# Kernel tuning notes

Measured on AMD Instinct MI355X. Metric: run time of the kernel, lower is better.

Reference implementation:

```python
"""One inference step (DEPTH layers) of a hybrid causal decoder trunk serving a prompt group and a sample group.

Layer (pre-RMSNorm, plain residual adds):
  xn = rmsnorm(h)
  one combined input projection xn @ w_in -> [GLU pair for mixer A (2*C_A) | u,v for mixer B (2*C_B) | branch gates (2*D_MODEL)]
  mixer A (Conformer conv module): GLU -> causal depthwise conv (width 31) -> LayerNorm over channels -> swish -> pointwise C_A->D_MODEL
  mixer B (chunked gMLP spatial gating): gelu -> u, v halves; u * (W_s[h] LN(v) + b[h]) over 128-position chunks, W_s lower-triangular per head group; -> pointwise C_B->D_MODEL
  merge: sigmoid(gate_A) * y_A + sigmoid(gate_B) * y_B, then one output projection D_MODEL->D_MODEL
  h = h + merge
  channel mixer (ConvFFN): up-projection to [a | b] (2*D_FF), causal depthwise conv (width 3) on a, gelu(conv(a)) * b, down-projection
  h = h + ffn
Final RMSNorm.

Inputs:
  x_prompt        (BATCH, SEQ, D_MODEL)            positions 0..SEQ-1
  x_sample        (DEC_BATCH, DEC_SEQ, D_MODEL)    positions PAST_LEN..PAST_LEN+DEC_SEQ-1
  state_conv_a    (DEPTH, DEC_BATCH, CONV_A_W-1, C_A)   last 30 GLU rows (mixer A conv input)
  state_ffn_conv  (DEPTH, DEC_BATCH, CONV_F_W-1, D_FF)  last 2 up-projected gate rows (ConvFFN conv input)
  weights with leading DEPTH axis (final norm gain: (D_MODEL,))
Outputs (tuple):
  y_prompt              (BATCH, SEQ, D_MODEL)
  y_sample              (DEC_BATCH, DEC_SEQ, D_MODEL)
  new_conv_a_prompt     (DEPTH, BATCH, CONV_A_W-1, C_A)
  new_conv_a_sample     (DEPTH, DEC_BATCH, CONV_A_W-1, C_A)
  new_chunk_v_sample    (DEPTH, DEC_BATCH, DEC_SEQ, C_B)   normalised v rows of the chunk opened at PAST_LEN
  new_ffn_conv_prompt   (DEPTH, BATCH, CONV_F_W-1, D_FF)
  new_ffn_conv_sample   (DEPTH, DEC_BATCH, CONV_F_W-1, D_FF)
"""
import jax, jax.numpy as jnp
from jax import lax

D_MODEL = 1024
BATCH = 8
SEQ = 2048
DEPTH = 1
DEC_BATCH = 128
DEC_SEQ = 4

C_A = D_MODEL
C_B = D_MODEL
CONV_A_W = 31
CHUNK = 128
H_B = 8
HD_B = C_B // H_B
D_FF = ((8 * D_MODEL // 3 + 127) // 128) * 128
CONV_F_W = 3
EPS = 1e-6
N_IN = 2 * C_A + 2 * C_B + 2 * D_MODEL


def _rmsnorm(x, g):
    xf = x.astype(jnp.float32)
    y = xf * lax.rsqrt(jnp.mean(xf * xf, axis=-1, keepdims=True) + EPS)
    return (y * g.astype(jnp.float32)).astype(x.dtype)


def _layernorm(x, g, b):
    xf = x.astype(jnp.float32)
    mu = jnp.mean(xf, axis=-1, keepdims=True)
    xc = xf - mu
    var = jnp.mean(xc * xc, axis=-1, keepdims=True)
    y = xc * lax.rsqrt(var + EPS) * g.astype(jnp.float32) + b.astype(jnp.float32)
    return y.astype(x.dtype)


def _causal_dwconv(x_full, w, b):
    c = x_full.shape[-1]
    out = lax.conv_general_dilated(
        x_full, w[:, None, :].astype(x_full.dtype), window_strides=(1,), padding='VALID',
        dimension_numbers=('NWC', 'WIO', 'NWC'), feature_group_count=c)
    return out + b.astype(out.dtype)


def _chunk_spatial_mix(v, w_s, b_s):
    n, t, c = v.shape
    L = min(t, CHUNK)
    t_pad = -(-t // L) * L
    if t_pad != t:
        v = jnp.pad(v, ((0, 0), (0, t_pad - t), (0, 0)))
    nc = t_pad // L
    vh = v.reshape(n, nc, L, H_B, HD_B)
    mask = jnp.tril(jnp.ones((L, L), dtype=bool))
    w = jnp.where(mask[None], w_s[:, :L, :L], 0.0).astype(v.dtype)
    bias = jnp.transpose(b_s[:, :L])[None, None, :, :, None].astype(v.dtype)
    s = jnp.einsum('hts,ncshd->ncthd', w, vh) + bias
    return s.reshape(n, t_pad, c)[:, :t]


def _token_mixers(xn, conv_prev, w_in, dw_a, b_dw_a, ln_a_g, ln_a_b, w_a_out,
                  ln_b_g, ln_b_b, w_s, b_s, w_b_out, w_out):
    proj = xn @ w_in.astype(xn.dtype)
    pa, pb, pg = jnp.split(proj, [2 * C_A, 2 * C_A + 2 * C_B], axis=-1)
    a_val, a_gate = jnp.split(pa, 2, axis=-1)
    glu = a_val * jax.nn.sigmoid(a_gate)
    glu_full = jnp.concatenate([conv_prev.astype(glu.dtype), glu], axis=1)
    conv_new = glu_full[:, -(CONV_A_W - 1):]
    ca = _causal_dwconv(glu_full, dw_a, b_dw_a)
    y_a = jax.nn.silu(_layernorm(ca, ln_a_g, ln_a_b)) @ w_a_out.astype(xn.dtype)
    z = jax.nn.gelu(pb, approximate=False)
    u, v = jnp.split(z, 2, axis=-1)
    v_n = _layernorm(v, ln_b_g, ln_b_b)
    y_b = (u * _chunk_spatial_mix(v_n, w_s, b_s)) @ w_b_out.astype(xn.dtype)
    g_a, g_b = jnp.split(jax.nn.sigmoid(pg), 2, axis=-1)
    out = (g_a * y_a + g_b * y_b) @ w_out.astype(xn.dtype)
    return out, conv_new, v_n


def _conv_ffn(xn, ffn_prev, w_up, dw_f, b_dw_f, w_down):
    h = xn @ w_up.astype(xn.dtype)
    a, b = jnp.split(h, 2, axis=-1)
    a_full = jnp.concatenate([ffn_prev.astype(a.dtype), a], axis=1)
    ffn_new = a_full[:, -(CONV_F_W - 1):]
    ac = _causal_dwconv(a_full, dw_f, b_dw_f)
    return (jax.nn.gelu(ac, approximate=False) * b) @ w_down.astype(xn.dtype), ffn_new


def setup_inputs(seed: int = 0) -> dict:
    key = jax.random.key(seed)
    ks = jax.random.split(key, 24)
    f32 = jnp.float32
    nrm = lambda k, shape, s: jax.random.normal(k, shape, f32) * s
    return {
        "x_prompt": nrm(ks[0], (BATCH, SEQ, D_MODEL), 1.0),
        "x_sample": nrm(ks[1], (DEC_BATCH, DEC_SEQ, D_MODEL), 1.0),
        "state_conv_a": nrm(ks[2], (DEPTH, DEC_BATCH, CONV_A_W - 1, C_A), 0.5),
        "state_ffn_conv": nrm(ks[3], (DEPTH, DEC_BATCH, CONV_F_W - 1, D_FF), 1.0),
        "g_mix": 1.0 + nrm(ks[4], (DEPTH, D_MODEL), 0.02),
        "w_in": nrm(ks[5], (DEPTH, D_MODEL, N_IN), D_MODEL ** -0.5),
        "dw_a": nrm(ks[6], (DEPTH, CONV_A_W, C_A), CONV_A_W ** -0.5),
        "b_dw_a": nrm(ks[7], (DEPTH, C_A), 0.01),
        "ln_a_g": 1.0 + nrm(ks[8], (DEPTH, C_A), 0.02),
        "ln_a_b": nrm(ks[9], (DEPTH, C_A), 0.01),
        "w_a_out": nrm(ks[10], (DEPTH, C_A, D_MODEL), C_A ** -0.5),
        "ln_b_g": 1.0 + nrm(ks[11], (DEPTH, C_B), 0.02),
        "ln_b_b": nrm(ks[12], (DEPTH, C_B), 0.01),
        "w_s": nrm(ks[13], (DEPTH, H_B, CHUNK, CHUNK), CHUNK ** -0.5),
        "b_s": 1.0 + nrm(ks[14], (DEPTH, H_B, CHUNK), 0.01),
        "w_b_out": nrm(ks[15], (DEPTH, C_B, D_MODEL), C_B ** -0.5),
        "w_out": nrm(ks[16], (DEPTH, D_MODEL, D_MODEL), D_MODEL ** -0.5),
        "g_ffn": 1.0 + nrm(ks[17], (DEPTH, D_MODEL), 0.02),
        "w_up": nrm(ks[18], (DEPTH, D_MODEL, 2 * D_FF), D_MODEL ** -0.5),
        "dw_f": nrm(ks[19], (DEPTH, CONV_F_W, D_FF), CONV_F_W ** -0.5),
        "b_dw_f": nrm(ks[20], (DEPTH, D_FF), 0.01),
        "w_down": nrm(ks[21], (DEPTH, D_FF, D_MODEL), D_FF ** -0.5),
        "g_final": 1.0 + nrm(ks[22], (D_MODEL,), 0.02),
    }


def reference(x_prompt, x_sample, state_conv_a, state_ffn_conv, g_mix, w_in, dw_a, b_dw_a,
              ln_a_g, ln_a_b, w_a_out, ln_b_g, ln_b_b, w_s, b_s, w_b_out, w_out,
              g_ffn, w_up, dw_f, b_dw_f, w_down, g_final):
    hp, hs = x_prompt, x_sample
    nb = x_prompt.shape[0]
    conv_p_list, conv_s_list, v_s_list, ffn_p_list, ffn_s_list = [], [], [], [], []
    for l in range(DEPTH):
        mix_w = (w_in[l], dw_a[l], b_dw_a[l], ln_a_g[l], ln_a_b[l], w_a_out[l],
                 ln_b_g[l], ln_b_b[l], w_s[l], b_s[l], w_b_out[l], w_out[l])
        ffn_w = (w_up[l], dw_f[l], b_dw_f[l], w_down[l])
        zero_conv = jnp.zeros((nb, CONV_A_W - 1, C_A), hp.dtype)
        zero_ffn = jnp.zeros((nb, CONV_F_W - 1, D_FF), hp.dtype)
        mp, conv_p, _ = _token_mixers(_rmsnorm(hp, g_mix[l]), zero_conv, *mix_w)
        hp = hp + mp
        fp, ffn_p = _conv_ffn(_rmsnorm(hp, g_ffn[l]), zero_ffn, *ffn_w)
        hp = hp + fp
        ms, conv_s, v_s = _token_mixers(_rmsnorm(hs, g_mix[l]), state_conv_a[l], *mix_w)
        hs = hs + ms
        fs, ffn_s = _conv_ffn(_rmsnorm(hs, g_ffn[l]), state_ffn_conv[l], *ffn_w)
        hs = hs + fs
        conv_p_list.append(conv_p)
        conv_s_list.append(conv_s)
        v_s_list.append(v_s)
        ffn_p_list.append(ffn_p)
        ffn_s_list.append(ffn_s)
    y_prompt = _rmsnorm(hp, g_final)
    y_sample = _rmsnorm(hs, g_final)
    new_conv_a_prompt = jnp.stack(conv_p_list, axis=0)
    new_conv_a_sample = jnp.stack(conv_s_list, axis=0)
    new_chunk_v_sample = jnp.stack(v_s_list, axis=0)
    new_ffn_conv_prompt = jnp.stack(ffn_p_list, axis=0)
    new_ffn_conv_sample = jnp.stack(ffn_s_list, axis=0)
    return (y_prompt, y_sample, new_conv_a_prompt, new_conv_a_sample, new_chunk_v_sample,
            new_ffn_conv_prompt, new_ffn_conv_sample)
```

## Files before the change

### kernel.hip

```cpp
#include <hip/hip_runtime.h>
#include <hip/hip_cooperative_groups.h>
#include <cstdio>
#include <cstdint>
namespace cg = cooperative_groups;
namespace pg8 {
#define PG8_LAS __attribute__((address_space(3)))
typedef unsigned short bf16_t;
typedef short bf16x8 __attribute__((ext_vector_type(8)));
typedef float f32x4 __attribute__((ext_vector_type(4)));
typedef unsigned u32x4 __attribute__((ext_vector_type(4)));
constexpr int BM = 256, BK = 64, HALF = 128, HTB = HALF * BK * 2  , STAGE_BYTES = 8 * HTB, NXCD = 8, WGM = 8;

__host__ __device__ __forceinline__ int lds_byte(int r, int c) { const int st = (r >> 4) * 2 + (c >> 5), rr = r & 15, cc = c & 31, ob = rr * 64 + cc * 2; return st * 1024 + (ob ^ (((ob >> 9) & 1) << 5)); }
__host__ __device__ __forceinline__ void stage_rc(int b, int& R, int& C) { const int st = b / 1024, sb = b % 1024, swz = sb ^ (((sb >> 9) & 1) << 5); R = (st >> 1) * 16 + swz / 64; C = (st & 1) * 32 + (swz % 64) / 2; }
__host__ __device__ __forceinline__ int perm32(int rho) { const int n = rho >> 4, i = rho & 15; return 8 * (i >> 2) + 4 * n + (i & 3); }

struct Unit { int pm, pn; };
struct Gemm { const bf16_t* A; const bf16_t* Bt; int M, N, K, lda; };

struct StaticOrder {
    int nM, nN, nwg, G, c;
    __host__ __device__ void init(int M, int N, int G_, int c_) { nM = M / BM; nN = N / BM; nwg = nM * nN; G = G_; c = c_; }
    __host__ __device__ bool next(int i, Unit& u) const {
        const long L = (long)i * G + c; if (L >= nwg) return false;
// ... 10 lines not shown
__device__ __forceinline__ f32x2 gelu_pk(f32x2 v) {
    const f32x2 av = __builtin_elementwise_abs(v), d = av * 0.2316418882f + 1.0f;
    f32x2 t; t.x = __builtin_amdgcn_rcpf(d.x); t.y = __builtin_amdgcn_rcpf(d.y);
    f32x2 q = t * 0.5307027145f + (-0.7265760135f); q = q * t + 0.7107068705f; q = q * t + (-0.142248368f); q = q * t + 0.127414796f; q = q * t;
    const f32x2 s = (v * v) * (-0.72134752044f);
    f32x2 e; e.x = __builtin_amdgcn_exp2f(s.x); e.y = __builtin_amdgcn_exp2f(s.y);
    const f32x2 m = v * (q * e), r = v - m;
    f32x2 o; o.x = v.x < 0.f ? m.x : r.x; o.y = v.y < 0.f ? m.y : r.y; return o;
}
typedef unsigned u32x2 __attribute__((ext_vector_type(2)));
__device__ __forceinline__ float sigm(float x) { return __builtin_amdgcn_rcpf(1.0f + __builtin_amdgcn_exp2f(x * -1.44269504089f)); }
__device__ __forceinline__ float bf_lo(unsigned u) { return __uint_as_float(u << 16); }
__device__ __forceinline__ float bf_hi(unsigned u) { return __uint_as_float(u & 0xffff0000u); }

struct EpiG1 {
    static constexpr bool PERM = true, AFTER_DRAIN = false;
    bf16_t* GLU; bf16_t* UV; bf16_t* GG;
    __device__ __forceinline__ void operator()(const f32x4 (&acc)[2][2][4][2], const Unit& u, int wr, int wc, int fr, int fq) const {
        const int row0 = u.pm * BM + wr * 64 + fr;
        if (u.pn < 8) {
            const int col = u.pn * 128 + wc * 32 + 8 * fq;
#pragma unroll
            for (int ai = 0; ai < 2; ++ai)
#pragma unroll
                for (int m = 0; m < 4; ++m) {
                    const f32x4 v0 = acc[ai][0][m][0], v1 = acc[ai][0][m][1], g0 = acc[ai][1][m][0], g1 = acc[ai][1][m][1];
                    u32x4 w; w.x = cvt_pk_bf16(v0[0] * sigm(g0[0]), v0[1] * sigm(g0[1])); w.y = cvt_pk_bf16(v0[2] * sigm(g0[2]), v0[3] * sigm(g0[3]));
                    w.z = cvt_pk_bf16(v1[0] * sigm(g1[0]), v1[1] * sigm(g1[1])); w.w = cvt_pk_bf16(v1[2] * sigm(g1[2]), v1[3] * sigm(g1[3]));
                    *(u32x4*)(GLU + (size_t)(row0 + ai * HALF + m * 16) * 1024 + col) = w; }
        } else {
            const bool isg = u.pn < 16;
            bf16_t* base = isg ? UV : GG;
            const int col0 = (isg ? (u.pn - 8) : (u.pn - 16)) * BM + wc * 32 + 8 * fq;
#pragma unroll
            for (int ai = 0; ai < 2; ++ai)
#pragma unroll
                for (int m = 0; m < 4; ++m) { bf16_t* rowp = base + (size_t)(row0 + ai * HALF + m * 16) * 2048 + col0;
#pragma unroll
                    for (int bj = 0; bj < 2; ++bj) { f32x4 v0 = acc[ai][bj][m][0], v1 = acc[ai][bj][m][1];
                        if (isg) { f32x2 a = gelu_pk((f32x2){v0[0], v0[1]}), b = gelu_pk((f32x2){v0[2], v0[3]}), c = gelu_pk((f32x2){v1[0], v1[1]}), d = gelu_pk((f32x2){v1[2], v1[3]});
                            v0 = (f32x4){a.x, a.y, b.x, b.y}; v1 = (f32x4){c.x, c.y, d.x, d.y}; }
                        else { v0 = (f32x4){sigm(v0[0]), sigm(v0[1]), sigm(v0[2]), sigm(v0[3])}; v1 = (f32x4){sigm(v1[0]), sigm(v1[1]), sigm(v1[2]), sigm(v1[3])}; }
                        u32x4 w; w.x = cvt_pk_bf16(v0[0], v0[1]); w.y = cvt_pk_bf16(v0[2], v0[3]); w.z = cvt_pk_bf16(v1[0], v1[1]); w.w = cvt_pk_bf16(v1[2], v1[3]);
                        *(u32x4*)(rowp + bj * HALF) = w; } }
        }
    }
};
template <int MODE> struct EpiMerge {
    static constexpr bool PERM = true, AFTER_DRAIN = false;
    bf16_t* MG; const bf16_t* GG;
    __device__ __forceinline__ void operator()(const f32x4 (&acc)[2][2][4][2], const Unit& u, int wr, int wc, int fr, int fq) const {
        const int row0 = u.pm * BM + wr * 64 + fr, col0 = u.pn * BM + wc * 32 + 8 * fq;
#pragma unroll
        for (int ai = 0; ai < 2; ++ai)
#pragma unroll
            for (int m = 0; m < 4; ++m) { const size_t row = (size_t)(row0 + ai * HALF + m * 16);
#pragma unroll
                for (int bj = 0; bj < 2; ++bj) { const int col = col0 + bj * HALF;
                    const u32x4 g = *(const u32x4*)(GG + row * 2048 + MODE * 1024 + col);
                    f32x4 v0 = acc[ai][bj][m][0], v1 = acc[ai][bj][m][1];
                    v0 = v0 * (f32x4){bf_lo(g.x), bf_hi(g.x), bf_lo(g.y), bf_hi(g.y)}; v1 = v1 * (f32x4){bf_lo(g.z), bf_hi(g.z), bf_lo(g.w), bf_hi(g.w)};
                    if (MODE == 1) { const u32x4 p = *(const u32x4*)(MG + row * 1024 + col);
                        v0 = v0 + (f32x4){bf_lo(p.x), bf_hi(p.x), bf_lo(p.y), bf_hi(p.y)}; v1 = v1 + (f32x4){bf_lo(p.z), bf_hi(p.z), bf_lo(p.w), bf_hi(p.w)}; }
                    u32x4 w; w.x = cvt_pk_bf16(v0[0], v0[1]); w.y = cvt_pk_bf16(v0[2], v0[3]); w.z = cvt_pk_bf16(v1[0], v1[1]); w.w = cvt_pk_bf16(v1[2], v1[3]);
                    *(u32x4*)(MG + row * 1024 + col) = w; }
                asm volatile("" ::: "memory"); }
    }
};
template <bool RB16> struct EpiRes {
    static constexpr bool PERM = false, AFTER_DRAIN = false;
    const float* R; const bf16_t* RB; float* Y; bf16_t* YB; float* ss;
    __device__ __forceinline__ void operator()(const f32x4 (&acc)[2][2][4][2], const Unit& u, int wr, int wc, int fr, int fq) const {
        const int row0 = u.pm * BM + wr * 64 + fr, col0 = u.pn * BM + wc * 32 + 4 * fq;
#pragma unroll
        for (int ai = 0; ai < 2; ++ai)
#pragma unroll
            for (int m = 0; m < 4; ++m) { const size_t row = (size_t)(row0 + ai * HALF + m * 16); float s = 0.f;
#pragma unroll
                for (int bj = 0; bj < 2; ++bj)
#pragma unroll
                    for (int n = 0; n < 2; ++n) { const size_t off = row * 1024 + col0 + bj * HALF + n * 16;
                        f32x4 h;
                        if (RB16) { const u32x2 p = *(const u32x2*)(RB + off); h = (f32x4){bf_lo(p.x), bf_hi(p.x), bf_lo(p.y), bf_hi(p.y)} + acc[ai][bj][m][n]; *(f32x4*)(Y + off) = h; }
                        else { h = *(const f32x4*)(R + off) + acc[ai][bj][m][n]; u32x2 w; w.x = cvt_pk_bf16(h[0], h[1]); w.y = cvt_pk_bf16(h[2], h[3]); *(u32x2*)(YB + off) = w; }
                        s += (h[0] * h[0] + h[1] * h[1]) + (h[2] * h[2] + h[3] * h[3]); }
                s += __shfl_xor(s, 16); s += __shfl_xor(s, 32);
                if (fq == 0) atomicAdd(ss + row, s);
                asm volatile("" ::: "memory"); }
    }
};
struct EpiUpFused {
    static constexpr bool PERM = true, AFTER_DRAIN = false;
    bf16_t* ACT; const float* ss; const float* dwf; const float* bdw; const float* stf; float* sideLast; float* sideFirst; float* out_fs;
    __device__ __forceinline__ void operator()(const f32x4 (&acc)[2][2][4][2], const Unit& u, int wr, int wc, int fr, int fq) const {
        constexpr int DFF_ = 2816, MP_ = 16384;
        const int cch = u.pn * 128 + wc * 32 + 8 * fq;
        const int lane = fq * 16 + fr, src1 = (lane & 48) | ((fr - 1) & 15), src2 = (lane & 48) | ((fr - 2) & 15);
        f32x4 w0[2], w1[2], w2[2], bs[2];
#pragma unroll
        for (int n = 0; n < 2; ++n) { w0[n] = *(const f32x4*)(dwf + cch + 4 * n); w1[n] = *(const f32x4*)(dwf + DFF_ + cch + 4 * n); w2[n] = *(const f32x4*)(dwf + 2 * DFF_ + cch + 4 * n); bs[n] = *(const f32x4*)(bdw + cch + 4 * n); }
        const bool sample = u.pm >= 64;
#pragma unroll
        for (int ai = 0; ai < 2; ++ai) {
            const int blk = u.pm * 4 + ai * 2 + wr;
            f32x4 p1[2], p2[2];
#pragma unroll
            for (int n = 0; n < 2; ++n) { p1[n] = (f32x4){0.f, 0.f, 0.f, 0.f}; p2[n] = (f32x4){0.f, 0.f, 0.f, 0.f}; }
#pragma unroll
            for (int m = 0; m < 4; ++m) {
                const int row = blk * 64 + 16 * m + fr;
                const float rs = __builtin_amdgcn_rsqf(ss[row] * (1.0f / 1024.0f) + 1e-6f);
                const int t4 = fr & 3, sq = (row - MP_) >> 2;
                u32x4 wout;
#pragma unroll
                for (int n = 0; n < 2; ++n) {
                    const f32x4 av = acc[ai][0][m][n] * rs, bv = acc[ai][1][m][n] * rs;
                    f32x4 r1, r2;
#pragma unroll
                    for (int j = 0; j < 4; ++j) { r1[j] = __shfl(av[j], src1); r2[j] = __shfl(av[j], src2); }
                    f32x4 x1, x2;
                    if (!sample) {
                        x1 = fr == 0 ? p1[n] : r1; x2 = fr < 2 ? p2[n] : r2;
                        if (m == 0 && fr < 2) { float* sf = sideFirst + ((size_t)(blk * 2 + fr) * 2) * DFF_ + cch + 4 * n; *(f32x4*)sf = av; *(f32x4*)(sf + DFF_) = bv; }
                        if (m == 3 && fr >= 14) *(f32x4*)(sideLast + (size_t)(blk * 2 + fr - 14) * DFF_ + cch + 4 * n) = av;
                    } else {
                        const f32x4 s0 = *(const f32x4*)(stf + ((size_t)sq * 2 + 0) * DFF_ + cch + 4 * n), s1 = *(const f32x4*)(stf + ((size_t)sq * 2 + 1) * DFF_ + cch + 4 * n);
                        x1 = t4 >= 1 ? r1 : s1; x2 = t4 >= 2 ? r2 : (t4 == 1 ? s1 : s0);
                        if (t4 >= 2) *(f32x4*)(out_fs + ((size_t)sq * 2 + (t4 - 2)) * DFF_ + cch + 4 * n) = av;
                    }
                    p1[n] = r1; p2[n] = r2;
                    const f32x4 cv = w0[n] * x2 + w1[n] * x1 + w2[n] * av + bs[n];
                    const f32x2 g0 = gelu_pk((f32x2){cv[0], cv[1]}), g1 = gelu_pk((f32x2){cv[2], cv[3]});
                    const unsigned lo = cvt_pk_bf16(g0.x * bv[0], g0.y * bv[1]), hi = cvt_pk_bf16(g1.x * bv[2], g1.y * bv[3]);
                    if (n == 0) { wout.x = lo; wout.y = hi; } else { wout.z = lo; wout.w = hi; }
                }
                *(u32x4*)(ACT + (size_t)row * DFF_ + cch) = wout;
            }
        }
    }
};
// ... 359 lines not shown
#pragma unroll 1
        for (int r = F.wave; r < 32; r += NWAVES) ln_silu_row(CB + r * DM, ACTA + (grow0 + base + r) * DM, a.in[8], a.in[9], F.lane);
        __syncthreads();
    }
}
__device__ __forceinline__ void convA_sample(const Frame& F0, const Args& a, const unsigned* G32, bf16* ACTA, int s, const float* hst, float* casout) {
    const Frame F = phase_frame(F0);
    const int c0 = 2 * F.tid;
    LAS float* CB = (LAS float*)F.lds;
    const float* dw = a.in[6];
    f32x2 w[CAW];
#pragma unroll
    for (int k = 0; k < CAW; ++k) w[k] = *(const f32x2*)(dw + k * DM + c0);
    const f32x2 bias = *(const f32x2*)(a.in[7] + c0);
    f32x2 o[4] = {bias, bias, bias, bias};
    const size_t grow0 = (size_t)MP + 4 * s;
#pragma unroll
    for (int i = 0; i < 34; ++i) {
        f32x2 x;
        if (i < 30) x = *(const f32x2*)(hst + i * DM + c0);
        else { const unsigned u = G32[(grow0 + (i - 30)) * 512 + F.tid]; x = (f32x2){blo(u), bhi(u)}; }
        if (i >= 4) *(f32x2*)(casout + (i - 4) * DM + c0) = x;
#pragma unroll
        for (int t = 0; t < 4; ++t) { const int k = i - t; if (k >= 0 && k < CAW) o[t] += x * w[k]; }
    }
#pragma unroll
    for (int t = 0; t < 4; ++t) *(LAS f32x2*)(CB + t * DM + c0) = o[t];
    __syncthreads();
    if (F.wave < 4) ln_silu_row(CB + F.wave * DM, ACTA + (grow0 + F.wave) * DM, a.in[8], a.in[9], F.lane);
    __syncthreads();
}

__device__ __forceinline__ void ln_stats16(const bf16* vrow, int lane, float (&x)[16], float& mean, float& rstd) {
    const v4u p = *(const v4u*)(vrow + 8 * lane), q = *(const v4u*)(vrow + 512 + 8 * lane);
    x[0] = blo(p.x); x[1] = bhi(p.x); x[2] = blo(p.y); x[3] = bhi(p.y); x[4] = blo(p.z); x[5] = bhi(p.z); x[6] = blo(p.w); x[7] = bhi(p.w);
    x[8] = blo(q.x); x[9] = bhi(q.x); x[10] = blo(q.y); x[11] = bhi(q.y); x[12] = blo(q.z); x[13] = bhi(q.z); x[14] = blo(q.w); x[15] = bhi(q.w);
    float s = 0.f;
#pragma unroll
    for (int i = 0; i < 16; ++i) s += x[i];
    mean = wave_sum(s) * (1.f / DM); float s2 = 0.f;
#pragma unroll
    for (int i = 0; i < 16; ++i) { const float d = x[i] - mean; s2 += d * d; }
    rstd = 1.0f / sqrtf(wave_sum(s2) * (1.f / DM) + EPS);
}
constexpr int VT_LD = 130, WT_LD = 136;
constexpr int MB_STAT = 0, MB_VT = 1024, MB_WT = MB_VT + 128 * VT_LD * 2 + 64;
static_assert(MB_WT % 16 == 0 && MB_WT + 128 * WT_LD * 2 <= 131072, "mixer-B LDS map");
__device__ __forceinline__ void mixB_prompt(const Frame& F0, const Args& a, bf16* UV, int ch, int hh) {
    const Frame F = phase_frame(F0);
    const size_t R0 = (size_t)ch * 128;
    LAS f32x2* STAT = (LAS f32x2*)(F.lds + MB_STAT);
    LAS unsigned char* VT = F.lds + MB_VT; LAS unsigned char* WT = F.lds + MB_WT;
    const float* lng = a.in[11]; const float* lnb = a.in[12]; const float* w_s = a.in[13]; const float* b_s = a.in[14];
    for (int i = 0; i < 16; ++i) { const int r = F.wave * 16 + i; float x[16], mean, rstd; ln_stats16(UV + (R0 + r) * 2048 + 1024, F.lane, x, mean, rstd); if (F.lane == 0) STAT[r] = (f32x2){mean, rstd}; }
    __syncthreads();
    const int lr = F.lane & 15, lq = F.lane >> 4;
    for (int hq = 0; hq < 4; ++hq) {
        const int h = hh * 4 + hq;
#pragma unroll
        for (int i = 0; i < 4; ++i) { const int idx = F.tid + NTHR * i, r = idx >> 4, cgp = idx & 15, c = h * 128 + cgp * 8;
            const v4u p = *(const v4u*)(UV + (R0 + r) * 2048 + 1024 + c); const f32x2 st = STAT[r];
            const f32x4 g0 = *(const f32x4*)(lng + c), g1 = *(const f32x4*)(lng + c + 4), b0 = *(const f32x4*)(lnb + c), b1 = *(const f32x4*)(lnb + c + 4);
            LAS unsigned* dst = (LAS unsigned*)(VT + (r * VT_LD + cgp * 8) * 2);
            dst[0] = pk2((blo(p.x) - st.x) * st.y * g0.x + b0.x, (bhi(p.x) - st.x) * st.y * g0.y + b0.y);
            dst[1] = pk2((blo(p.y) - st.x) * st.y * g0.z + b0.z, (bhi(p.y) - st.x) * st.y * g0.w + b0.w);
            dst[2] = pk2((blo(p.z) - st.x) * st.y * g1.x + b1.x, (bhi(p.z) - st.x) * st.y * g1.y + b1.y);
            dst[3] = pk2((blo(p.w) - st.x) * st.y * g1.z + b1.z, (bhi(p.w) - st.x) * st.y * g1.w + b1.w); }
#pragma unroll
        for (int i = 0; i < 8; ++i) { const int idx = F.tid + NTHR * i, t = idx >> 5, sg = idx & 31;
            const f32x4 wv = *(const f32x4*)(w_s + ((size_t)h * 128 + t) * 128 + sg * 4); const int s0 = sg * 4;
            v2u o; o.x = pk2(s0 <= t ? wv.x : 0.f, s0 + 1 <= t ? wv.y : 0.f); o.y = pk2(s0 + 2 <= t ? wv.z : 0.f, s0 + 3 <= t ? wv.w : 0.f);
            *(LAS v2u*)(WT + (t * WT_LD + s0) * 2) = o; }
        __syncthreads();
        bf16x8 af[4];
#pragma unroll
        for (int ks = 0; ks < 4; ++ks) {
#pragma unroll
            for (int kk = 0; kk < 8; ++kk) af[ks][kk] = (short)*(const LAS unsigned short*)(VT + ((32 * ks + 8 * lq + kk) * VT_LD + 16 * F.wave + lr) * 2);
        }
#pragma unroll
        for (int tb = 0; tb < 8; ++tb) {
            f32x4 acc = (f32x4){0.f, 0.f, 0.f, 0.f};
#pragma unroll
            for (int ks = 0; ks < 4; ++ks) {
                if (32 * ks <= 16 * tb + 15) {
                    const bf16x8 bfr = *(const LAS bf16x8*)(WT + ((16 * tb + lr) * WT_LD + 32 * ks + 8 * lq) * 2);
                    acc = __builtin_amdgcn_mfma_f32_16x16x32_bf16(af[ks], bfr, acc, 0, 0, 0);
                }
            }
            const int t = 16 * tb + lr, c = h * 128 + 16 * F.wave + 4 * lq;
            bf16* up = UV + (R0 + t) * 2048 + c;
            const v2u uu = *(const v2u*)up; const float bsv = b_s[h * 128 + t];
            v2u o; o.x = pk2(blo(uu.x) * (acc[0] + bsv), bhi(uu.x) * (acc[1] + bsv)); o.y = pk2(blo(uu.y) * (acc[2] + bsv), bhi(uu.y) * (acc[3] + bsv));
            *(v2u*)up = o;
        }
        __syncthreads();
    }
}
__device__ __forceinline__ void mixB_sample(const Frame& F0, const Args& a, bf16* UV, int s, float* out_vs) {
    const Frame F = phase_frame(F0);
    LAS float* SV = (LAS float*)F.lds;
    const float* lng = a.in[11]; const float* lnb = a.in[12]; const float* w_s = a.in[13]; const float* b_s = a.in[14];
    const size_t R0 = (size_t)MP + 4 * s;
    if (F.wave < 4) {
        const int t = F.wave; float x[16], mean, rstd; ln_stats16(UV + (R0 + t) * 2048 + 1024, F.lane, x, mean, rstd);
#pragma unroll
        for (int hf = 0; hf < 2; ++hf) { const int c = 512 * hf + 8 * F.lane;
#pragma unroll
            for (int q = 0; q < 2; ++q) { const f32x4 g = *(const f32x4*)(lng + c + 4 * q), b = *(const f32x4*)(lnb + c + 4 * q);
                const f32x4 xv = (f32x4){x[8 * hf + 4 * q], x[8 * hf + 4 * q + 1], x[8 * hf + 4 * q + 2], x[8 * hf + 4 * q + 3]};
                const f32x4 y = (xv - mean) * rstd * g + b;
                *(f32x4*)(out_vs + ((size_t)4 * s + t) * DM + c + 4 * q) = y; *(LAS f32x4*)(SV + t * DM + c + 4 * q) = y; } }
    }
    __syncthreads();
    const int c0 = 2 * F.tid, h = c0 >> 7;
#pragma unroll
    for (int t = 0; t < 4; ++t) {
        const float bsv = b_s[h * 128 + t]; float s0 = bsv, s1 = bsv;
#pragma unroll
        for (int sp = 0; sp <= t; ++sp) { const float wv = w_s[((size_t)h * 128 + t) * 128 + sp]; const f32x2 vv = *(const LAS f32x2*)(SV + sp * DM + c0); s0 += wv * vv.x; s1 += wv * vv.y; }
        unsigned* up = (unsigned*)(UV + (R0 + t) * 2048 + c0); const unsigned uu = *up;
        *up = pk2(blo(uu) * s0, bhi(uu) * s1);
    }
    __syncthreads();
}

__device__ __forceinline__ void ld8f(const float* p, float (&x)[8]) { const f32x4 a = *(const f32x4*)p, b = *(const f32x4*)(p + 4); x[0] = a.x; x[1] = a.y; x[2] = a.z; x[3] = a.w; x[4] = b.x; x[5] = b.y; x[6] = b.z; x[7] = b.w; }
__device__ __forceinline__ void st8f(float* p, const float (&x)[8]) { *(f32x4*)p = (f32x4){x[0], x[1], x[2], x[3]}; *(f32x4*)(p + 4) = (f32x4){x[4], x[5], x[6], x[7]}; }
__device__ __forceinline__ void p6_fixup(const Frame& F0, const Args& a, float* out) {
    const Frame F = phase_frame(F0);
    bf16* ACT = (bf16*)(a.ws + WS_ACT); const float* SL = (const float*)(a.ws + WS_SL); const float* SF = (const float*)(a.ws + WS_SF);
    constexpr int NG = DFF / 8, NIT = 256 * 2 * NG;
    const float* dwf = a.in[19]; const float* bdw = a.in[20];
    for (int it = F.vcu * NTHR + F.tid; it < NIT; it += F.G * NTHR) {
        const int bi = it / NG, cgp = it - bi * NG, c = cgp * 8, blk = bi >> 1, i = bi & 1;
        if ((blk & 31) != 0) {
            float l0[8], l1[8], f0[8], f1[8], fb[8], w0[8], w1[8], w2[8], bs[8];
            ld8f(SL + ((size_t)(blk - 1) * 2 + 0) * DFF + c, l0); ld8f(SL + ((size_t)(blk - 1) * 2 + 1) * DFF + c, l1);
            ld8f(SF + ((size_t)(blk * 2 + 0) * 2 + 0) * DFF + c, f0); ld8f(SF + ((size_t)(blk * 2 + 1) * 2 + 0) * DFF + c, f1); ld8f(SF + ((size_t)(blk * 2 + i) * 2 + 1) * DFF + c, fb);
            ld8f(dwf + c, w0); ld8f(dwf + DFF + c, w1); ld8f(dwf + 2 * DFF + c, w2); ld8f(bdw + c, bs);
            float o[8];
#pragma unroll
            for (int j = 0; j < 8; j += 2) {
                const float x2a = i == 0 ? l0[j] : l1[j], x1a = i == 0 ? l1[j] : f0[j], x0a = i == 0 ? f0[j] : f1[j];
                const float x2b = i == 0 ? l0[j + 1] : l1[j + 1], x1b = i == 0 ? l1[j + 1] : f0[j + 1], x0b = i == 0 ? f0[j + 1] : f1[j + 1];
                f32x2 cv = (f32x2){x2a * w0[j] + x1a * w1[j] + x0a * w2[j] + bs[j], x2b * w0[j + 1] + x1b * w1[j + 1] + x0b * w2[j + 1] + bs[j + 1]};
                cv = pg8::gelu_pk(cv); o[j] = cv.x * fb[j]; o[j + 1] = cv.y * fb[j + 1]; }
            v4u w; w.x = pk2(o[0], o[1]); w.y = pk2(o[2], o[3]); w.z = pk2(o[4], o[5]); w.w = pk2(o[6], o[7]);
            *(v4u*)(ACT + ((size_t)blk * 64 + i) * DFF + c) = w;
        }
        if ((blk & 31) == 31) { float l[8]; ld8f(SL + ((size_t)blk * 2 + i) * DFF + c, l); st8f(out + O_FP + ((size_t)(blk >> 5) * 2 + i) * DFF + c, l); }
    }
}

struct SmallSrc { const bf16* A; int lda; const bf16* Bt; };
template <int NSRC, class Epi>
__device__ __forceinline__ void small_gemm(const Frame& F0, const SmallSrc (&src)[NSRC], int K, int N, const Epi& E) {
    const Frame F = phase_frame(F0);
    const int fr = F.lane & 15, fq = F.lane >> 4;
    const int ntn = N / 16, ntiles = (MS / 16) * ntn;
    for (int tile = F.vcu * NWAVES + F.wave; tile < ntiles; tile += F.G * NWAVES) {
        const int tm = tile / ntn, tn = tile - tm * ntn;
        f32x4 acc[NSRC];
#pragma unroll
        for (int sidx = 0; sidx < NSRC; ++sidx) {
            const bf16* ap = src[sidx].A + (size_t)(16 * tm + fr) * src[sidx].lda + 8 * fq;
            const bf16* bp = src[sidx].Bt + (size_t)(16 * tn + fr) * K + 8 * fq;
            f32x4 c = (f32x4){0.f, 0.f, 0.f, 0.f};
#pragma unroll 1
            for (int k = 0; k < K; k += 256) {
                bf16x8 af[8], bfm[8];
#pragma unroll
                for (int i = 0; i < 8; ++i) { af[i] = *(const bf16x8*)(ap + k + 32 * i); bfm[i] = *(const bf16x8*)(bp + k + 32 * i); }
#pragma unroll
                for (int i = 0; i < 8; ++i) c = __builtin_amdgcn_mfma_f32_16x16x32_bf16(bfm[i], af[i], c, 0, 0, 0);
            }
            acc[sidx] = c;
        }
        E(acc, 16 * tm + fr, 16 * tn + 4 * fq, fq);
    }
}
struct SEpiMerge {
    bf16* MG; const bf16* GG;
    __device__ __forceinline__ void operator()(const f32x4 (&acc)[2], int r, int c, int fq) const {
        const size_t row = (size_t)MP + r;
        const v2u ga = *(const v2u*)(GG + row * 2048 + c), gb = *(const v2u*)(GG + row * 2048 + 1024 + c);
        v2u o; o.x = pk2(blo(ga.x) * acc[0][0] + blo(gb.x) * acc[1][0], bhi(ga.x) * acc[0][1] + bhi(gb.x) * acc[1][1]);
        o.y = pk2(blo(ga.y) * acc[0][2] + blo(gb.y) * acc[1][2], bhi(ga.y) * acc[0][3] + bhi(gb.y) * acc[1][3]);
        *(v2u*)(MG + row * DM + c) = o;
    }
};
template <bool RB16> struct SEpiRes {
    const float* R; const bf16* RB; float* Y; bf16* YB; float* ss;
    __device__ __forceinline__ void operator()(const f32x4 (&acc)[1], int r, int c, int fq) const {
        const size_t off = (size_t)r * DM + c;
        f32x4 h;
        if (RB16) { const v2u p = *(const v2u*)(RB + off); h = (f32x4){blo(p.x), bhi(p.x), blo(p.y), bhi(p.y)} + acc[0]; *(f32x4*)(Y + off) = h; }
        else { h = *(const f32x4*)(R + off) + acc[0]; v2u w; w.x = pk2(h[0], h[1]); w.y = pk2(h[2], h[3]); *(v2u*)(YB + off) = w; }
        float sq = (h[0] * h[0] + h[1] * h[1]) + (h[2] * h[2] + h[3] * h[3]);
        sq += __shfl_xor(sq, 16); sq += __shfl_xor(sq, 32);
        if (fq == 0) atomicAdd(ss + r, sq);
    }
};

__global__ void __launch_bounds__(NTHR, 2) fwd_mega(Args a) {
    extern __shared__ __attribute__((aligned(16))) unsigned char lds_raw[];
    cg::grid_group grid = cg::this_grid();
    Frame F; F.lds = (LAS unsigned char*)lds_raw; F.tid = threadIdx.x; F.lane = F.tid & 63; F.wave = __builtin_amdgcn_readfirstlane(F.tid >> 6);
    F.G = gridDim.x; { const int bx = blockIdx.x; F.vcu = (F.G % 8 == 0) ? (bx % 8) * (F.G / 8) + bx / 8 : bx; }
    unsigned char* ws = a.ws; float* out = a.out;
    volatile LAS unsigned* bst = (volatile LAS unsigned*)(F.lds + 131072 + 64);
    if (F.tid < 2) bst[F.tid] = 0u;
    __syncthreads();
    bf16* XN = (bf16*)(ws + WS_XN); bf16* GLU = (bf16*)(ws + WS_GLU); bf16* UV = (bf16*)(ws + WS_UV); bf16* GG = (bf16*)(ws + WS_GG);
    bf16* MG = (bf16*)(ws + WS_MG); bf16* ACT = (bf16*)(ws + WS_ACT); bf16* ACTA = (bf16*)(out + O_Y);
    float* ss1 = (float*)(ws + WS_SS1); float* ss2 = (float*)(ws + WS_SS2);

    const XcdBarrier bar = xcd_barrier_post((unsigned*)(ws + WS_BAR), bst);
    if (a.ws == nullptr) grid.sync();
    p0_weights(F, a, 0, I_IN, F.vcu * NWAVES + F.wave, F.G * NWAVES);
    p0_rows(F, a);
    xcd_barrier(bar);
    { pg8::Gemm g{XN, (const bf16*)(ws + WS_WIN), MT, NIN, DM, DM}; pg8::StaticOrder S; S.init(MT, NIN, F.G, (int)blockIdx.x);
      pg8::EpiG1 E{GLU, UV, GG};
      pg8::gemm_phase<pg8::EpiG1, pg8::StaticOrder, true, true>(F.lds, g, S, E);
      const int nu = (MT / 256) * (NIN / 256), extra = nu % F.G;
      if (extra == 0) p0_weights(F, a, I_IN, NITEMS, (int)blockIdx.x * NWAVES + F.wave, F.G * NWAVES);
      else if ((int)blockIdx.x >= extra) p0_weights(F, a, I_IN, NITEMS, ((int)blockIdx.x - extra) * NWAVES + F.wave, (F.G - extra) * NWAVES); }
    xcd_barrier(bar);
    for (int u = F.vcu; u < 256; u += F.G) {
        mixB_prompt(F, a, UV, u >> 1, u & 1);
        { const int b = u >> 5, t0 = (u & 31) * 64; const bool last = (u & 31) == 31;
          convA_prompt(F, a, (const unsigned*)GLU, ACTA, (size_t)b * SEQ + t0, t0 > 0, last ? out + O_CAP + (size_t)b * 30 * DM : nullptr); }
        if (u < 128) convA_sample(F, a, (const unsigned*)GLU, ACTA, u, a.in[2] + (size_t)u * 30 * DM, out + O_CAS + (size_t)u * 30 * DM);
        else mixB_sample(F, a, UV, u - 128, out + O_VS);
    }
    xcd_barrier(bar);
    { const SmallSrc src[2] = {{ACTA + (size_t)MP * DM, DM, (const bf16*)(ws + WS_WA)}, {UV + (size_t)MP * 2048, 2048, (const bf16*)(ws + WS_WB)}};
      SEpiMerge E{MG, GG}; small_gemm<2, SEpiMerge>(F, src, DM, DM, E); }
    { pg8::Gemm g{ACTA, (const bf16*)(ws + WS_WA), MP, DM, DM, DM}; pg8::StaticOrder S; S.init(MP, DM, F.G, (int)blockIdx.x);
      pg8::EpiMerge<0> E{MG, GG};
      pg8::gemm_phase<pg8::EpiMerge<0>, pg8::StaticOrder, true, true>(F.lds, g, S, E); }
    { pg8::Gemm g{UV, (const bf16*)(ws + WS_WB), MP, DM, DM, 2048}; pg8::StaticOrder S; S.init(MP, DM, F.G, (int)blockIdx.x);
      pg8::EpiMerge<1> E{MG, GG};
      pg8::gemm_phase<pg8::EpiMerge<1>, pg8::StaticOrder, true, true>(F.lds, g, S, E); }
    xcd_barrier(bar);
    { const SmallSrc src[1] = {{MG + (size_t)MP * DM, DM, (const bf16*)(ws + WS_WO)}};
      SEpiRes<false> E{a.in[1], nullptr, nullptr, XN + (size_t)MP * DM, ss1 + MP}; small_gemm<1, SEpiRes<false>>(F, src, DM, DM, E); }
    { pg8::Gemm g{MG, (const bf16*)(ws + WS_WO), MP, DM, DM, DM}; pg8::StaticOrder S; S.init(MP, DM, F.G, (int)blockIdx.x);
      pg8::EpiRes<false> E{a.in[0], nullptr, nullptr, XN, ss1};
      pg8::gemm_phase<pg8::EpiRes<false>, pg8::StaticOrder, true, true>(F.lds, g, S, E); }
    xcd_barrier(bar);
    { pg8::Gemm g{XN, (const bf16*)(ws + WS_WUP), MT, NUP, DM, DM}; pg8::StaticOrder S; S.init(MT, NUP, F.G, (int)blockIdx.x);
      pg8::EpiUpFused E{ACT, ss1, a.in[19], a.in[20], a.in[3], (float*)(ws + WS_SL), (float*)(ws + WS_SF), out + O_FS};
      pg8::gemm_phase<pg8::EpiUpFused, pg8::StaticOrder, true, true>(F.lds, g, S, E); }
    xcd_barrier(bar);
    p6_fixup(F, a, out);
    xcd_barrier(bar);
    { const SmallSrc src[1] = {{ACT + (size_t)MP * DFF, DFF, (const bf16*)(ws + WS_WDN)}};
      SEpiRes<true> E{nullptr, XN + (size_t)MP * DM, out + O_Y + (size_t)MP * DM, nullptr, ss2 + MP}; small_gemm<1, SEpiRes<true>>(F, src, DFF, DM, E); }
    { pg8::Gemm g{ACT, (const bf16*)(ws + WS_WDN), MP, DM, DFF, DFF}; pg8::StaticOrder S; S.init(MP, DM, F.G, (int)blockIdx.x);
      pg8::EpiRes<true> E{nullptr, XN, out + O_Y, nullptr, ss2};
      pg8::gemm_phase<pg8::EpiRes<true>, pg8::StaticOrder, true, true>(F.lds, g, S, E); }
    xcd_barrier(bar);
    { const Frame F8 = phase_frame(F); const float* gf = a.in[22];
      for (int m = F8.vcu * NWAVES + F8.wave; m < MT; m += F.G * NWAVES) {
          f32x4* yr = (f32x4*)(out + O_Y + (size_t)m * DM) + F8.lane; const f32x4* gr = (const f32x4*)gf + F8.lane;
          const float rstd = 1.0f / sqrtf(ss2[m] * (1.f / DM) + EPS);
#pragma unroll
          for (int j = 0; j < 4; ++j) yr[64 * j] = yr[64 * j] * rstd * gr[64 * j]; } }
}

extern "C" void kernel_launch(void* const* d_in, const int* in_sizes, int n_in, void* d_out, int out_size, void* d_ws, size_t ws_size, hipStream_t stream) {
    static int grid = 0;
    if (grid == 0) {
        if (n_in != 23 || (size_t)out_size != O_END || ws_size < WS_END) { fprintf(stderr, "kernel_launch: unexpected shapes: n_in %d out %d ws %zu\n", n_in, out_size, ws_size); grid = -1; return; }
        int dev = 0, cus = 0, per_cu = 0;
        if (hipGetDevice(&dev) != hipSuccess || hipDeviceGetAttribute(&cus, hipDeviceAttributeMultiprocessorCount, dev) != hipSuccess) { grid = -1; return; }
        if (hipFuncSetAttribute((const void*)fwd_mega, hipFuncAttributeMaxDynamicSharedMemorySize, LDS_BYTES) != hipSuccess) { fprintf(stderr, "kernel_launch: hipFuncSetAttribute failed\n"); grid = -1; return; }
        if (hipOccupancyMaxActiveBlocksPerMultiprocessor(&per_cu, (const void*)fwd_mega, NTHR, LDS_BYTES) != hipSuccess || per_cu < 1) { fprintf(stderr, "kernel_launch: occupancy query says %d\n", per_cu); per_cu = 1; }
        (void)hipGetLastError();
        grid = cus * 1;
        fprintf(stderr, "kernel_launch: cus %d per_cu %d grid %d\n", cus, per_cu, grid);
    }
    if (grid < 0) return;
    if (hipMemsetAsync((char*)d_ws + WS_BAR, 0, XCD_BAR_WORDS * 4, stream) != hipSuccess) { fprintf(stderr, "kernel_launch: memset failed\n"); return; }
    Args a{};
    for (int i = 0; i < 23; ++i) a.in[i] = (const float*)d_in[i];
    a.out = (float*)d_out; a.ws = (unsigned char*)d_ws;
    void* args[] = {&a};
    hipError_t e = hipLaunchCooperativeKernel((const void*)fwd_mega, dim3(grid), dim3(NTHR), args, LDS_BYTES, stream);
    if (e != hipSuccess) fprintf(stderr, "kernel_launch: cooperative launch failed: %s (grid %d)\n", hipGetErrorString(e), grid);
}
```

Baseline: 932.3 us.

## Batch global loads ahead of use in epilogues, LN stats, small GEMM and final norm

Several memory-bound sections of the megakernel now issue all their global loads before consuming them, so more loads are in flight per wave. This covers the merge and residual epilogues, the mixer-B LayerNorm statistics (now a single pass over sum and sum of squares across 8 rows), the gating writeback, and the final RMSNorm, which now handles 4 rows per iteration. The small GEMM moves to 32x32 tiles per wave with double-buffered register loads and a different tile-to-wave mapping. The changes raise register pressure, and the single-pass variance is less numerically robust than the two-pass form.

Measured after the change: 892.4 us. -4.3%, faster.

```diff
diff --git a/kernel.hip b/kernel.hip
--- a/kernel.hip
+++ b/kernel.hip
@@ -86,19 +86,26 @@
     __device__ __forceinline__ void operator()(const f32x4 (&acc)[2][2][4][2], const Unit& u, int wr, int wc, int fr, int fq) const {
         const int row0 = u.pm * BM + wr * 64 + fr, col0 = u.pn * BM + wc * 32 + 8 * fq;
 #pragma unroll
-        for (int ai = 0; ai < 2; ++ai)
-#pragma unroll
-            for (int m = 0; m < 4; ++m) { const size_t row = (size_t)(row0 + ai * HALF + m * 16);
-#pragma unroll
-                for (int bj = 0; bj < 2; ++bj) { const int col = col0 + bj * HALF;
-                    const u32x4 g = *(const u32x4*)(GG + row * 2048 + MODE * 1024 + col);
+        for (int ai = 0; ai < 2; ++ai) {
+            u32x4 gv[4][2], pv[4][2];
+#pragma unroll
+            for (int m = 0; m < 4; ++m)
+#pragma unroll
+                for (int bj = 0; bj < 2; ++bj) { const size_t row = (size_t)(row0 + ai * HALF + m * 16); const int col = col0 + bj * HALF;
+                    gv[m][bj] = *(const u32x4*)(GG + row * 2048 + MODE * 1024 + col);
+                    if (MODE == 1) pv[m][bj] = *(const u32x4*)(MG + row * 1024 + col); }
+#pragma unroll
+            for (int m = 0; m < 4; ++m)
+#pragma unroll
+                for (int bj = 0; bj < 2; ++bj) { const size_t row = (size_t)(row0 + ai * HALF + m * 16); const int col = col0 + bj * HALF;
+                    const u32x4 g = gv[m][bj];
                     f32x4 v0 = acc[ai][bj][m][0], v1 = acc[ai][bj][m][1];
                     v0 = v0 * (f32x4){bf_lo(g.x), bf_hi(g.x), bf_lo(g.y), bf_hi(g.y)}; v1 = v1 * (f32x4){bf_lo(g.z), bf_hi(g.z), bf_lo(g.w), bf_hi(g.w)};
-                    if (MODE == 1) { const u32x4 p = *(const u32x4*)(MG + row * 1024 + col);
+                    if (MODE == 1) { const u32x4 p = pv[m][bj];
                         v0 = v0 + (f32x4){bf_lo(p.x), bf_hi(p.x), bf_lo(p.y), bf_hi(p.y)}; v1 = v1 + (f32x4){bf_lo(p.z), bf_hi(p.z), bf_lo(p.w), bf_hi(p.w)}; }
                     u32x4 w; w.x = cvt_pk_bf16(v0[0], v0[1]); w.y = cvt_pk_bf16(v0[2], v0[3]); w.z = cvt_pk_bf16(v1[0], v1[1]); w.w = cvt_pk_bf16(v1[2], v1[3]);
                     *(u32x4*)(MG + row * 1024 + col) = w; }
-                asm volatile("" ::: "memory"); }
+            asm volatile("" ::: "memory"); }
     }
 };
 template <bool RB16> struct EpiRes {
@@ -109,17 +116,28 @@
 #pragma unroll
         for (int ai = 0; ai < 2; ++ai)
 #pragma unroll
-            for (int m = 0; m < 4; ++m) { const size_t row = (size_t)(row0 + ai * HALF + m * 16); float s = 0.f;
-#pragma unroll
-                for (int bj = 0; bj < 2; ++bj)
-#pragma unroll
-                    for (int n = 0; n < 2; ++n) { const size_t off = row * 1024 + col0 + bj * HALF + n * 16;
-                        f32x4 h;
-                        if (RB16) { const u32x2 p = *(const u32x2*)(RB + off); h = (f32x4){bf_lo(p.x), bf_hi(p.x), bf_lo(p.y), bf_hi(p.y)} + acc[ai][bj][m][n]; *(f32x4*)(Y + off) = h; }
-                        else { h = *(const f32x4*)(R + off) + acc[ai][bj][m][n]; u32x2 w; w.x = cvt_pk_bf16(h[0], h[1]); w.y = cvt_pk_bf16(h[2], h[3]); *(u32x2*)(YB + off) = w; }
-                        s += (h[0] * h[0] + h[1] * h[1]) + (h[2] * h[2] + h[3] * h[3]); }
-                s += __shfl_xor(s, 16); s += __shfl_xor(s, 32);
-                if (fq == 0) atomicAdd(ss + row, s);
+            for (int mh = 0; mh < 4; mh += 2) {
+                f32x4 rv[2][2][2];
+#pragma unroll
+                for (int mm = 0; mm < 2; ++mm)
+#pragma unroll
+                    for (int bj = 0; bj < 2; ++bj)
+#pragma unroll
+                        for (int n = 0; n < 2; ++n) { const size_t off = (size_t)(row0 + ai * HALF + (mh + mm) * 16) * 1024 + col0 + bj * HALF + n * 16;
+                            if (RB16) { const u32x2 p = *(const u32x2*)(RB + off); rv[mm][bj][n] = (f32x4){bf_lo(p.x), bf_hi(p.x), bf_lo(p.y), bf_hi(p.y)}; }
+                            else rv[mm][bj][n] = *(const f32x4*)(R + off); }
+#pragma unroll
+                for (int mm = 0; mm < 2; ++mm) { const int m = mh + mm; const size_t row = (size_t)(row0 + ai * HALF + m * 16); float s = 0.f;
+#pragma unroll
+                    for (int bj = 0; bj < 2; ++bj)
+#pragma unroll
+                        for (int n = 0; n < 2; ++n) { const size_t off = row * 1024 + col0 + bj * HALF + n * 16;
+                            const f32x4 h = rv[mm][bj][n] + acc[ai][bj][m][n];
+                            if (RB16) *(f32x4*)(Y + off) = h;
+                            else { u32x2 w; w.x = cvt_pk_bf16(h[0], h[1]); w.y = cvt_pk_bf16(h[2], h[3]); *(u32x2*)(YB + off) = w; }
+                            s += (h[0] * h[0] + h[1] * h[1]) + (h[2] * h[2] + h[3] * h[3]); }
+                    s += __shfl_xor(s, 16); s += __shfl_xor(s, 32);
+                    if (fq == 0) atomicAdd(ss + row, s); }
                 asm volatile("" ::: "memory"); }
     }
 };
@@ -585,7 +603,28 @@
     LAS f32x2* STAT = (LAS f32x2*)(F.lds + MB_STAT);
     LAS unsigned char* VT = F.lds + MB_VT; LAS unsigned char* WT = F.lds + MB_WT;
     const float* lng = a.in[11]; const float* lnb = a.in[12]; const float* w_s = a.in[13]; const float* b_s = a.in[14];
-    for (int i = 0; i < 16; ++i) { const int r = F.wave * 16 + i; float x[16], mean, rstd; ln_stats16(UV + (R0 + r) * 2048 + 1024, F.lane, x, mean, rstd); if (F.lane == 0) STAT[r] = (f32x2){mean, rstd}; }
+#pragma unroll 1
+    for (int i0 = 0; i0 < 16; i0 += 8) {
+        v4u pp[8], qq[8];
+#pragma unroll
+        for (int i = 0; i < 8; ++i) { const bf16* vrow = UV + (R0 + F.wave * 16 + i0 + i) * 2048 + 1024; pp[i] = *(const v4u*)(vrow + 8 * F.lane); qq[i] = *(const v4u*)(vrow + 512 + 8 * F.lane); }
+        float sm[8], sq[8];
+#pragma unroll
+        for (int i = 0; i < 8; ++i) { float x[16]; const v4u p = pp[i], q = qq[i];
+            x[0] = blo(p.x); x[1] = bhi(p.x); x[2] = blo(p.y); x[3] = bhi(p.y); x[4] = blo(p.z); x[5] = bhi(p.z); x[6] = blo(p.w); x[7] = bhi(p.w);
+            x[8] = blo(q.x); x[9] = bhi(q.x); x[10] = blo(q.y); x[11] = bhi(q.y); x[12] = blo(q.z); x[13] = bhi(q.z); x[14] = blo(q.w); x[15] = bhi(q.w);
+            float s1 = 0.f, s2 = 0.f;
+#pragma unroll
+            for (int k = 0; k < 16; ++k) { s1 += x[k]; s2 += x[k] * x[k]; }
+            sm[i] = s1; sq[i] = s2; }
+#pragma unroll
+        for (int o = 1; o < 64; o <<= 1) {
+#pragma unroll
+            for (int i = 0; i < 8; ++i) { sm[i] += __shfl_xor(sm[i], o); sq[i] += __shfl_xor(sq[i], o); } }
+        if (F.lane == 0) {
+#pragma unroll
+            for (int i = 0; i < 8; ++i) { const float mean = sm[i] * (1.f / DM), var = fmaxf(sq[i] * (1.f / DM) - mean * mean, 0.f); STAT[F.wave * 16 + i0 + i] = (f32x2){mean, 1.0f / sqrtf(var + EPS)}; } }
+    }
     __syncthreads();
     const int lr = F.lane & 15, lq = F.lane >> 4;
     for (int hq = 0; hq < 4; ++hq) {
@@ -611,6 +650,10 @@
 #pragma unroll
             for (int kk = 0; kk < 8; ++kk) af[ks][kk] = (short)*(const LAS unsigned short*)(VT + ((32 * ks + 8 * lq + kk) * VT_LD + 16 * F.wave + lr) * 2);
         }
+        v2u uu[8]; float bsv[8];
+#pragma unroll
+        for (int tb = 0; tb < 8; ++tb) { uu[tb] = *(const v2u*)(UV + (R0 + 16 * tb + lr) * 2048 + h * 128 + 16 * F.wave + 4 * lq); bsv[tb] = b_s[h * 128 + 16 * tb + lr]; }
+        v2u oo[8];
 #pragma unroll
         for (int tb = 0; tb < 8; ++tb) {
             f32x4 acc = (f32x4){0.f, 0.f, 0.f, 0.f};
@@ -621,12 +664,10 @@
                     acc = __builtin_amdgcn_mfma_f32_16x16x32_bf16(af[ks], bfr, acc, 0, 0, 0);
                 }
             }
-            const int t = 16 * tb + lr, c = h * 128 + 16 * F.wave + 4 * lq;
-            bf16* up = UV + (R0 + t) * 2048 + c;
-            const v2u uu = *(const v2u*)up; const float bsv = b_s[h * 128 + t];
-            v2u o; o.x = pk2(blo(uu.x) * (acc[0] + bsv), bhi(uu.x) * (acc[1] + bsv)); o.y = pk2(blo(uu.y) * (acc[2] + bsv), bhi(uu.y) * (acc[3] + bsv));
-            *(v2u*)up = o;
-        }
+            oo[tb].x = pk2(blo(uu[tb].x) * (acc[0] + bsv[tb]), bhi(uu[tb].x) * (acc[1] + bsv[tb])); oo[tb].y = pk2(blo(uu[tb].y) * (acc[2] + bsv[tb]), bhi(uu[tb].y) * (acc[3] + bsv[tb]));
+        }
+#pragma unroll
+        for (int tb = 0; tb < 8; ++tb) *(v2u*)(UV + (R0 + 16 * tb + lr) * 2048 + h * 128 + 16 * F.wave + 4 * lq) = oo[tb];
         __syncthreads();
     }
 }
@@ -691,26 +732,40 @@
 __device__ __forceinline__ void small_gemm(const Frame& F0, const SmallSrc (&src)[NSRC], int K, int N, const Epi& E) {
     const Frame F = phase_frame(F0);
     const int fr = F.lane & 15, fq = F.lane >> 4;
-    const int ntn = N / 16, ntiles = (MS / 16) * ntn;
-    for (int tile = F.vcu * NWAVES + F.wave; tile < ntiles; tile += F.G * NWAVES) {
+    const int ntn = N / 32, ntiles = (MS / 32) * ntn;
+    for (int tile = F.wave * F.G + F.vcu; tile < ntiles; tile += F.G * NWAVES) {
         const int tm = tile / ntn, tn = tile - tm * ntn;
-        f32x4 acc[NSRC];
+        f32x4 acc[NSRC][2][2];
 #pragma unroll
         for (int sidx = 0; sidx < NSRC; ++sidx) {
-            const bf16* ap = src[sidx].A + (size_t)(16 * tm + fr) * src[sidx].lda + 8 * fq;
-            const bf16* bp = src[sidx].Bt + (size_t)(16 * tn + fr) * K + 8 * fq;
-            f32x4 c = (f32x4){0.f, 0.f, 0.f, 0.f};
+            const bf16* ap = src[sidx].A + (size_t)(32 * tm + fr) * src[sidx].lda + 8 * fq;
+            const bf16* bp = src[sidx].Bt + (size_t)(32 * tn + fr) * K + 8 * fq;
+            const size_t a16 = (size_t)16 * src[sidx].lda, b16 = (size_t)16 * K;
+            f32x4 c00 = (f32x4){0.f, 0.f, 0.f, 0.f}, c01 = c00, c10 = c00, c11 = c00;
+            bf16x8 a0[2][4], b0[2][4], a1[2][4], b1[2][4];
+#define SG_LOAD(A_, B_, kk) do { _Pragma("unroll") for (int i = 0; i < 4; ++i) { A_[0][i] = *(const bf16x8*)(ap + (kk) + 32 * i); A_[1][i] = *(const bf16x8*)(ap + a16 + (kk) + 32 * i); \
+        B_[0][i] = *(const bf16x8*)(bp + (kk) + 32 * i); B_[1][i] = *(const bf16x8*)(bp + b16 + (kk) + 32 * i); } } while (0)
+#define SG_MMA(A_, B_) do { _Pragma("unroll") for (int i = 0; i < 4; ++i) { c00 = __builtin_amdgcn_mfma_f32_16x16x32_bf16(B_[0][i], A_[0][i], c00, 0, 0, 0); c01 = __builtin_amdgcn_mfma_f32_16x16x32_bf16(B_[1][i], A_[0][i], c01, 0, 0, 0); \
+        c10 = __builtin_amdgcn_mfma_f32_16x16x32_bf16(B_[0][i], A_[1][i], c10, 0, 0, 0); c11 = __builtin_amdgcn_mfma_f32_16x16x32_bf16(B_[1][i], A_[1][i], c11, 0, 0, 0); } } while (0)
+            SG_LOAD(a0, b0, 0);
 #pragma unroll 1
             for (int k = 0; k < K; k += 256) {
-                bf16x8 af[8], bfm[8];
-#pragma unroll
-                for (int i = 0; i < 8; ++i) { af[i] = *(const bf16x8*)(ap + k + 32 * i); bfm[i] = *(const bf16x8*)(bp + k + 32 * i); }
-#pragma unroll
-                for (int i = 0; i < 8; ++i) c = __builtin_amdgcn_mfma_f32_16x16x32_bf16(bfm[i], af[i], c, 0, 0, 0);
+                SG_LOAD(a1, b1, k + 128);
+                SG_MMA(a0, b0);
+                if (k + 256 < K) SG_LOAD(a0, b0, k + 256);
+                SG_MMA(a1, b1);
             }
-            acc[sidx] = c;
-        }
-        E(acc, 16 * tm + fr, 16 * tn + 4 * fq, fq);
+#undef SG_LOAD
+#undef SG_MMA
+            acc[sidx][0][0] = c00; acc[sidx][0][1] = c01; acc[sidx][1][0] = c10; acc[sidx][1][1] = c11;
+        }
+#pragma unroll
+        for (int i = 0; i < 2; ++i)
+#pragma unroll
+            for (int j = 0; j < 2; ++j) { f32x4 sub[NSRC];
+#pragma unroll
+                for (int sidx = 0; sidx < NSRC; ++sidx) sub[sidx] = acc[sidx][i][j];
+                E(sub, 32 * tm + 16 * i + fr, 32 * tn + 16 * j + 4 * fq, fq); }
     }
 }
 struct SEpiMerge {
@@ -796,12 +851,19 @@
       pg8::EpiRes<true> E{nullptr, XN, out + O_Y, nullptr, ss2};
       pg8::gemm_phase<pg8::EpiRes<true>, pg8::StaticOrder, true, true>(F.lds, g, S, E); }
     xcd_barrier(bar);
-    { const Frame F8 = phase_frame(F); const float* gf = a.in[22];
-      for (int m = F8.vcu * NWAVES + F8.wave; m < MT; m += F.G * NWAVES) {
-          f32x4* yr = (f32x4*)(out + O_Y + (size_t)m * DM) + F8.lane; const f32x4* gr = (const f32x4*)gf + F8.lane;
-          const float rstd = 1.0f / sqrtf(ss2[m] * (1.f / DM) + EPS);
-#pragma unroll
-          for (int j = 0; j < 4; ++j) yr[64 * j] = yr[64 * j] * rstd * gr[64 * j]; } }
+    { const Frame F8 = phase_frame(F); const f32x4* gr = (const f32x4*)a.in[22] + F8.lane;
+      const int NGW = F.G * NWAVES;
+      for (int m = F8.vcu * NWAVES + F8.wave; m < MT; m += 4 * NGW) {
+          f32x4 v[4][4]; float rstd[4];
+#pragma unroll
+          for (int q = 0; q < 4; ++q) { const int mq = (m + q * NGW < MT) ? m + q * NGW : m; const f32x4* yr = (const f32x4*)(out + O_Y + (size_t)mq * DM) + F8.lane;
+              rstd[q] = ss2[mq];
+#pragma unroll
+              for (int j = 0; j < 4; ++j) v[q][j] = yr[64 * j]; }
+#pragma unroll
+          for (int q = 0; q < 4; ++q) { if (m + q * NGW < MT) { f32x4* yw = (f32x4*)(out + O_Y + (size_t)(m + q * NGW) * DM) + F8.lane; const float r = 1.0f / sqrtf(rstd[q] * (1.f / DM) + EPS);
+#pragma unroll
+              for (int j = 0; j < 4; ++j) yw[64 * j] = v[q][j] * r * gr[64 * j]; } } } }
 }
 
 extern "C" void kernel_launch(void* const* d_in, const int* in_sizes, int n_in, void* d_out, int out_size, void* d_ws, size_t ws_size, hipStream_t stream) {
```
